# Optimization experiments

Measured on AMD Instinct MI355X. Metric: run time of the kernel, lower is better.

## Reference

```python
import jax, jax.numpy as jnp
from jax import lax
import numpy as np

D_MODEL = 1024
BATCH = 2
SEQ = 8192
DEPTH = 1

CHUNK = 64
N_MEM = 256
HGRN_HEADS = 4
HGRN_DK = 128
HGRN_DV = 128
HGRN_QK = HGRN_HEADS * HGRN_DK
HGRN_WIDTH = HGRN_HEADS * HGRN_DV
SB_HEADS = 8
SB_HEAD_DIM = 64
SB_WIDTH = SB_HEADS * SB_HEAD_DIM
SB_BLOCK = 128
XATTN_HEADS = 4
XATTN_HEAD_DIM = D_MODEL // XATTN_HEADS
D_FF = ((8 * D_MODEL // 3 + 255) // 256) * 256
EPS = 1e-6
IN_SIZES = (HGRN_QK, HGRN_QK, HGRN_WIDTH, HGRN_WIDTH, SB_WIDTH, SB_WIDTH, SB_WIDTH)
IN_OFFSETS = tuple(int(v) for v in np.cumsum(IN_SIZES)[:-1])
D_IN = int(sum(IN_SIZES))


def rms_norm(x, gain):
    xf = x.astype(jnp.float32)
    y = xf * lax.rsqrt(jnp.mean(xf * xf, axis=-1, keepdims=True) + EPS)
    return (y * gain.astype(jnp.float32)).astype(x.dtype)


def hgrn2_mixer(q, f_pre, i, g, lb, norm_gain):
    B, T, _ = q.shape
    nc = T // CHUNK
    f32 = jnp.float32
    lbf = lb.astype(f32)
    q = jax.nn.silu(q.astype(f32))
    f = lbf + (1.0 - lbf) * jax.nn.sigmoid(f_pre.astype(f32))
    k = 1.0 - f
    log_f = jnp.log(f)

    def to_chunks(t, d):
        return t.reshape(B, nc, CHUNK, HGRN_HEADS, d).transpose(1, 0, 3, 2, 4)

    qc = to_chunks(q, HGRN_DK)
    kc = to_chunks(k, HGRN_DK)
    lfc = to_chunks(log_f, HGRN_DK)
    vc = to_chunks(i.astype(f32), HGRN_DV)
    tri = jnp.tril(jnp.ones((CHUNK, CHUNK), dtype=bool))[:, :, None]

    def step(S, xs):
        q_c, k_c, lf_c, v_c = xs
        b = jnp.cumsum(lf_c, axis=-2)
        diff = b[:, :, :, None, :] - b[:, :, None, :, :]
        decay = jnp.where(tri, jnp.exp(jnp.where(tri, diff, 0.0)), 0.0)
        scores = jnp.einsum('bhtd,bhsd,bhtsd->bhts', q_c, k_c, decay)
        o = (jnp.einsum('bhts,bhsv->bhtv', scores, v_c)
             + jnp.einsum('bhtd,bhdv->bhtv', q_c * jnp.exp(b), S))
        b_last = b[:, :, -1:, :]
        S = (jnp.exp(b_last[:, :, 0, :])[..., None] * S
             + jnp.einsum('bhsd,bhsv->bhdv', k_c * jnp.exp(b_last - b), v_c))
        return S, o

    S0 = jnp.zeros((B, HGRN_HEADS, HGRN_DK, HGRN_DV), f32)
    _, o = lax.scan(step, S0, (qc, kc, lfc, vc))
    o = o.transpose(1, 0, 3, 2, 4).reshape(B, T, HGRN_HEADS, HGRN_DV)
    o = rms_norm(o, norm_gain.reshape(HGRN_HEADS, HGRN_DV)).reshape(B, T, HGRN_WIDTH)
    return (o * jax.nn.silu(g.astype(f32))).astype(g.dtype)


def stick_breaking_mixer(q, k, v):
    B, T, _ = q.shape
    f32 = jnp.float32
    nq = T // SB_BLOCK
    scale = SB_HEAD_DIM ** -0.5
    qh = q.astype(f32).reshape(B, T, SB_HEADS, SB_HEAD_DIM).transpose(0, 2, 1, 3)
    kh = k.astype(f32).reshape(B, T, SB_HEADS, SB_HEAD_DIM).transpose(0, 2, 1, 3)
    vh = v.astype(f32).reshape(B, T, SB_HEADS, SB_HEAD_DIM).transpose(0, 2, 1, 3)
    qb = qh.reshape(B, SB_HEADS, nq, SB_BLOCK, SB_HEAD_DIM).transpose(2, 0, 1, 3, 4)
    key_pos = jnp.arange(T)

    def block(args):
        q_blk, blk = args
        z = jnp.einsum('bhqd,bhkd->bhqk', q_blk, kh) * scale
        q_pos = blk * SB_BLOCK + jnp.arange(SB_BLOCK)
        causal = key_pos[None, :] < q_pos[:, None]
        log_rest = jnp.where(causal, jax.nn.log_sigmoid(-z), 0.0)
        between = lax.cumsum(log_rest, axis=3, reverse=True) - log_rest
        log_a = jax.nn.log_sigmoid(z) + between
        a = jnp.where(causal, jnp.exp(log_a), 0.0)
        return jnp.einsum('bhqk,bhkd->bhqd', a, vh)

    o = lax.map(block, (qb, jnp.arange(nq)))
    o = o.transpose(1, 0, 3, 2, 4).reshape(B, T, SB_WIDTH)
    return o.astype(q.dtype)


def cross_attention(h, m, w_q, w_kv, w_o):
    B, T, _ = h.shape
    f32 = jnp.float32
    q = (h @ w_q).reshape(B, T, XATTN_HEADS, XATTN_HEAD_DIM)
    k, v = jnp.split(m @ w_kv, 2, axis=-1)
    k = k.reshape(B, N_MEM, XATTN_HEADS, XATTN_HEAD_DIM)
    v = v.reshape(B, N_MEM, XATTN_HEADS, XATTN_HEAD_DIM)
    s = jnp.einsum('bthd,bnhd->bhtn', q.astype(f32), k.astype(f32)) * (XATTN_HEAD_DIM ** -0.5)
    p = jax.nn.softmax(s, axis=-1)
    o = jnp.einsum('bhtn,bnhd->bthd', p, v.astype(f32)).reshape(B, T, D_MODEL)
    return o.astype(h.dtype) @ w_o


def swiglu(h, w_in, w_out):
    gate, up = jnp.split(h @ w_in, 2, axis=-1)
    return (jax.nn.silu(gate) * up) @ w_out


def setup_inputs(seed: int = 0) -> dict:
    key = jax.random.key(seed)
    ks = jax.random.split(key, 20)

    def w(k, shape, fan_in):
        return jax.random.normal(k, shape, jnp.float32) * fan_in ** -0.5

    def gain(k, shape):
        return 1.0 + 0.02 * jax.random.normal(k, shape, jnp.float32)

    return dict(
        x=jax.random.normal(ks[0], (BATCH, SEQ, D_MODEL), jnp.float32),
        mem=jax.random.normal(ks[1], (BATCH, N_MEM, D_MODEL), jnp.float32),
        g_mix=gain(ks[2], (DEPTH, D_MODEL)),
        w_in=w(ks[3], (DEPTH, D_MODEL, D_IN), D_MODEL),
        lb_table=0.5 * jax.random.normal(ks[4], (DEPTH + 1, HGRN_QK), jnp.float32),
        g_hgrn=gain(ks[5], (DEPTH, HGRN_WIDTH)),
        w_gate=w(ks[6], (DEPTH, D_MODEL, 2 * D_MODEL), D_MODEL),
        w_proj_a=w(ks[7], (DEPTH, HGRN_WIDTH, D_MODEL), HGRN_WIDTH),
        w_proj_b=w(ks[8], (DEPTH, SB_WIDTH, D_MODEL), SB_WIDTH),
        w_out=w(ks[9], (DEPTH, D_MODEL, D_MODEL), D_MODEL),
        g_xattn=gain(ks[10], (DEPTH, D_MODEL)),
        g_mem=gain(ks[11], (DEPTH, D_MODEL)),
        w_xq=w(ks[12], (DEPTH, D_MODEL, D_MODEL), D_MODEL),
        w_xkv=w(ks[13], (DEPTH, D_MODEL, 2 * D_MODEL), D_MODEL),
        w_xo=w(ks[14], (DEPTH, D_MODEL, D_MODEL), D_MODEL),
        g_ffn=gain(ks[15], (DEPTH, D_MODEL)),
        w_ffn_in=w(ks[16], (DEPTH, D_MODEL, 2 * D_FF), D_MODEL),
        w_ffn_out=w(ks[17], (DEPTH, D_FF, D_MODEL), D_FF),
        g_final=gain(ks[18], (D_MODEL,)),
    )


def reference(x, mem, g_mix, w_in, lb_table, g_hgrn, w_gate, w_proj_a, w_proj_b, w_out,
              g_xattn, g_mem, w_xq, w_xkv, w_xo, g_ffn, w_ffn_in, w_ffn_out, g_final):
    lb_all = jnp.cumsum(jax.nn.softmax(lb_table.astype(jnp.float32), axis=0), axis=0)
    for l in range(DEPTH):
        h = rms_norm(x, g_mix[l])
        q_a, f_a, i_a, o_a, q_b, k_b, v_b = jnp.split(h @ w_in[l], IN_OFFSETS, axis=-1)
        y_a = hgrn2_mixer(q_a, f_a, i_a, o_a, lb_all[l], g_hgrn[l])
        y_b = stick_breaking_mixer(q_b, k_b, v_b)
        gate_a, gate_b = jnp.split(jax.nn.sigmoid(h @ w_gate[l]), 2, axis=-1)
        merged = gate_a * (y_a @ w_proj_a[l]) + gate_b * (y_b @ w_proj_b[l])
        x = x + merged @ w_out[l]
        x = x + cross_attention(rms_norm(x, g_xattn[l]), rms_norm(mem, g_mem[l]),
                                w_xq[l], w_xkv[l], w_xo[l])
        x = x + swiglu(rms_norm(x, g_ffn[l]), w_ffn_in[l], w_ffn_out[l])
    return rms_norm(x, g_final)
```

## Files before the change

### kernel.hip

```cpp
#include <hip/hip_runtime.h>
#include <hip/hip_cooperative_groups.h>
#include <cstdio>
#include <cstdint>
namespace cg = cooperative_groups;
namespace pg8 {
#define PG8_LAS __attribute__((address_space(3)))
typedef unsigned short bf16_t;
typedef short bf16x8 __attribute__((ext_vector_type(8)));
typedef float f32x4 __attribute__((ext_vector_type(4)));
typedef unsigned u32x4 __attribute__((ext_vector_type(4)));
constexpr int BM = 256, BK = 64, HALF = 128, HTB = HALF * BK * 2  , STAGE_BYTES = 8 * HTB, NXCD = 8, WGM = 8;

__host__ __device__ __forceinline__ int lds_byte(int r, int c) { const int st = (r >> 4) * 2 + (c >> 5), rr = r & 15, cc = c & 31, ob = rr * 64 + cc * 2; return st * 1024 + (ob ^ (((ob >> 9) & 1) << 5)); }
__host__ __device__ __forceinline__ void stage_rc(int b, int& R, int& C) { const int st = b / 1024, sb = b % 1024, swz = sb ^ (((sb >> 9) & 1) << 5); R = (st >> 1) * 16 + swz / 64; C = (st & 1) * 32 + (swz % 64) / 2; }
__host__ __device__ __forceinline__ int perm32(int rho) { const int n = rho >> 4, i = rho & 15; return 8 * (i >> 2) + 4 * n + (i & 3); }

struct Unit { int pm, pn; };
struct Gemm { const bf16_t* A; const bf16_t* Bt; int M, N, K; };

struct StaticOrder {
    int nM, nN, nwg, G, c;
    __host__ __device__ void init(int M, int N, int G_, int c_) { nM = M / BM; nN = N / BM; nwg = nM * nN; G = G_; c = c_; }
    __host__ __device__ bool next(int i, Unit& u) const {
        const long L = (long)i * G + c; if (L >= nwg) return false;
        int wgid = (int)L; { const int q = nwg / NXCD, r = nwg % NXCD, xcd = wgid % NXCD, off = wgid / NXCD; wgid = (xcd < r ? xcd * (q + 1) : r * (q + 1) + (xcd - r) * q) + off; }
        const int nig = WGM * nN, gid = wgid / nig, fm = gid * WGM, gsz = (nM - fm) < WGM ? (nM - fm) : WGM;
        u.pm = fm + ((wgid % nig) % gsz); u.pn = (wgid % nig) / gsz; return true;
    }
    __device__ __forceinline__ void a_ready(const Unit&) const {}
    __device__ __forceinline__ void done(const Unit&) const {}
};
typedef unsigned u32x2 __attribute__((ext_vector_type(2)));

__device__ __forceinline__ unsigned cvt_pk_bf16(float lo, float hi) { unsigned r; asm volatile("v_cvt_pk_bf16_f32 %0, %1, %2" : "=v"(r) : "v"(lo), "v"(hi)); return r; }
__device__ __forceinline__ float bf2f(unsigned short b) { return __uint_as_float((unsigned)b << 16); }
__device__ __forceinline__ float bflo(unsigned w) { return __uint_as_float(w << 16); }
__device__ __forceinline__ float bfhi(unsigned w) { return __uint_as_float(w & 0xffff0000u); }
__device__ __forceinline__ float fsigmoid(float x) { return __builtin_amdgcn_rcpf(1.f + __expf(-x)); }
__device__ __forceinline__ float fsilu(float x) { return x * fsigmoid(x); }
constexpr float RMS_EPS = 1e-6f;

struct EpiMain {
    static constexpr bool PERM = true, AFTER_DRAIN = false;
    bf16_t *QA, *GA, *QB, *KB, *GATE; float* LF; const float* lbt;
    __device__ __forceinline__ void operator()(const f32x4 (&acc)[2][2][4][2], const Unit& u, int wr, int wc, int fr, int fq) const {
        const int pn = u.pn; const int row0 = u.pm * BM + wr * 64 + fr; const int cin = wc * 32 + 8 * fq;
        if (pn == 2 || pn == 3) {
#pragma unroll
            for (int bj = 0; bj < 2; ++bj) {
                const int col = (pn - 2) * 256 + bj * HALF + cin;
                float lb[8];
#pragma unroll
                for (int e = 0; e < 8; ++e) { const float t0 = lbt[col + e], t1 = lbt[512 + col + e]; lb[e] = 1.f / (1.f + __expf(t1 - t0)); }
#pragma unroll
                for (int ai = 0; ai < 2; ++ai)
#pragma unroll
                    for (int m = 0; m < 4; ++m) {
                        float* p = LF + (size_t)(row0 + ai * HALF + m * 16) * 512 + col;
                        const f32x4 v0 = acc[ai][bj][m][0], v1 = acc[ai][bj][m][1]; f32x4 o0, o1;
#pragma unroll
                        for (int e = 0; e < 4; ++e) { o0[e] = __logf(lb[e] + (1.f - lb[e]) * fsigmoid(v0[e])); o1[e] = __logf(lb[4 + e] + (1.f - lb[4 + e]) * fsigmoid(v1[e])); }
                        *(f32x4*)p = o0; *(f32x4*)(p + 4) = o1;
                    }
            }
            return;
        }
        int mode; bf16_t* O; int ldc, colt;
        if (pn < 2) { mode = 1; O = QA; ldc = 512; colt = pn * 256; }
        else if (pn < 6) { mode = 1; O = GA; ldc = 512; colt = (pn - 4) * 256; }
        else if (pn < 8) { mode = 2; O = QB; ldc = 512; colt = (pn - 6) * 256; }
        else if (pn < 10) { mode = 0; O = KB; ldc = 512; colt = (pn - 8) * 256; }
        else { mode = 3; O = GATE; ldc = 2048; colt = (pn - 10) * 256; }
#pragma unroll
        for (int ai = 0; ai < 2; ++ai)
#pragma unroll
            for (int m = 0; m < 4; ++m) { bf16_t* rowp = O + (size_t)(row0 + ai * HALF + m * 16) * ldc + colt + cin;
#pragma unroll
                for (int bj = 0; bj < 2; ++bj) { f32x4 v0 = acc[ai][bj][m][0], v1 = acc[ai][bj][m][1];
                    if (mode == 1) {
#pragma unroll
                        for (int e = 0; e < 4; ++e) { v0[e] = fsilu(v0[e]); v1[e] = fsilu(v1[e]); } }
                    else if (mode == 2) { v0 = v0 * 0.125f; v1 = v1 * 0.125f; }
                    else if (mode == 3) {
#pragma unroll
                        for (int e = 0; e < 4; ++e) { v0[e] = fsigmoid(v0[e]); v1[e] = fsigmoid(v1[e]); } }
                    u32x4 w; w.x = cvt_pk_bf16(v0[0], v0[1]); w.y = cvt_pk_bf16(v0[2], v0[3]); w.z = cvt_pk_bf16(v1[0], v1[1]); w.w = cvt_pk_bf16(v1[2], v1[3]);
                    *(u32x4*)(rowp + bj * HALF) = w; } }
    }
};
struct EpiStore {
    static constexpr bool PERM = true, AFTER_DRAIN = false;
    bf16_t* O; int ldc;
    __device__ __forceinline__ void operator()(const f32x4 (&acc)[2][2][4][2], const Unit& u, int wr, int wc, int fr, int fq) const {
        const int row0 = u.pm * BM + wr * 64 + fr; const int col0 = u.pn * BM + wc * 32 + 8 * fq;
#pragma unroll
        for (int ai = 0; ai < 2; ++ai)
#pragma unroll
// ... 185 lines not shown
    PG8_BAR;
    if constexpr (Epi::AFTER_DRAIN) { E.fused(acc, cur, wr, wc, fr, fq, lds, wid, lane); S.done(cur); }
#undef PG8_SA
#undef PG8_SB
#undef PG8_STAGE
#undef PG8_LDA
#undef PG8_LDB
#undef PG8_MMA
#undef PG8_WAIT_V
#undef PG8_WAIT_L
#undef PG8_BAR
#undef PG8_SCHED
}
}
#define LAS __attribute__((address_space(3)))
using pg8::bf16_t; using pg8::cvt_pk_bf16; using pg8::bf2f; using pg8::bflo; using pg8::bfhi; using pg8::fsigmoid; using pg8::fsilu; using pg8::RMS_EPS;
typedef short bf16x8 __attribute__((ext_vector_type(8)));
typedef short s16x4 __attribute__((ext_vector_type(4)));
typedef float f32x4 __attribute__((ext_vector_type(4)));
typedef float f32x16 __attribute__((ext_vector_type(16)));
typedef unsigned u32x4 __attribute__((ext_vector_type(4)));
typedef unsigned u32x2 __attribute__((ext_vector_type(2)));
#define MFMA32(a, b, c) __builtin_amdgcn_mfma_f32_32x32x16_bf16((a), (b), (c), 0, 0, 0)
#define MFMA16(a, b, c) __builtin_amdgcn_mfma_f32_16x16x32_bf16((a), (b), (c), 0, 0, 0)
#define DI __device__ __forceinline__
DI int crow(int reg, int h) { return (reg & 3) + 8 * (reg >> 2) + 4 * h; }
DI unsigned short f2bf(float f) { unsigned u = __float_as_uint(f); return (unsigned short)((u + 0x7fffu + ((u >> 16) & 1u)) >> 16); }
DI unsigned pk2(float lo, float hi) { return (unsigned)f2bf(lo) | ((unsigned)f2bf(hi) << 16); }
#define LDS_WAIT() asm volatile("s_waitcnt lgkmcnt(0)" ::: "memory")

#define RLX_AGENT __ATOMIC_RELAXED, __HIP_MEMORY_SCOPE_AGENT
#define XB_TMO      128
#define XB_XCNT(j)  (256  + 64 * (j))
#define XB_XSUB(j)  (1280 + 64 * (j))
#define XB_XGEN(j)  (2304 + 64 * (j))
#define XB_TOP      3328
#define XB_TOPGEN   3392
#define XCD_BAR_WORDS 3456
#define XB_SPIN_CAP (1u << 18)

__device__ __forceinline__ unsigned xb_ld(unsigned* p)              { return __hip_atomic_load(p, __ATOMIC_RELAXED, __HIP_MEMORY_SCOPE_AGENT); }
__device__ __forceinline__ unsigned xb_add(unsigned* p, unsigned v) { return __hip_atomic_fetch_add(p, v, __ATOMIC_RELAXED, __HIP_MEMORY_SCOPE_AGENT); }
__device__ __forceinline__ unsigned xb_xcc_id() { return (unsigned)__builtin_amdgcn_s_getreg((3 << 11) | 20) & 0xFu; }
#define XB_SPIN(cond, bar) do { unsigned _sp = 0; while (cond) { __builtin_amdgcn_s_sleep(1); \
// ... 92 lines not shown
#pragma unroll
    for (int j = 0; j < 4; ++j) { const f32x4 gg = gr[64 * j];
        o8[64 * j] = (unsigned long long)pk2(v[j].x * rstd * gg.x, v[j].y * rstd * gg.y) | ((unsigned long long)pk2(v[j].z * rstd * gg.z, v[j].w * rstd * gg.w) << 32); }
}

DI void hgrn_a_item(LAS unsigned char* lds, int item, const float* LF, const bf16_t* VT, bf16_t* U, float* GAM) {
    const int tid = threadIdx.x, lane = tid & 63, wave = tid >> 6;
    const int bh = item >> 7, c = item & 127, b = bh >> 2, h = bh & 3;
    const size_t row0 = (size_t)b * T + c * 64;
    LAS float* PT = (LAS float*)(lds + 32768);
    LAS bf16_t* KT = (LAS bf16_t*)(lds + 34816);
    const int d = tid & 127, part = tid >> 7;
    float lf[16], bb[16];
#pragma unroll
    for (int j = 0; j < 16; ++j) lf[j] = LF[(row0 + part * 16 + j) * 512 + h * 128 + d];
    float run = 0.f;
#pragma unroll
    for (int j = 0; j < 16; ++j) { run += lf[j]; bb[j] = run; }
    PT[part * 128 + d] = run;
    __syncthreads();
    float off = 0.f, tot = 0.f;
#pragma unroll
    for (int p = 0; p < 4; ++p) { const float v = PT[p * 128 + d]; if (p < part) off += v; tot += v; }
    unsigned pk[8];
#pragma unroll
    for (int j = 0; j < 16; j += 2) { const float k0 = (1.f - __expf(lf[j])) * __expf(tot - (bb[j] + off)), k1 = (1.f - __expf(lf[j + 1])) * __expf(tot - (bb[j + 1] + off)); pk[j >> 1] = cvt_pk_bf16(k0, k1); }
    LAS u32x4* dst = (LAS u32x4*)(KT + d * 72 + part * 16);
    dst[0] = (u32x4){pk[0], pk[1], pk[2], pk[3]}; dst[1] = (u32x4){pk[4], pk[5], pk[6], pk[7]};
    if (part == 0) GAM[(size_t)item * 128 + d] = __expf(tot);
    __syncthreads();
    const int r = lane & 31, hh = lane >> 5, mt = wave >> 1, ntb = (wave & 1) * 2;
    f32x16 acc0, acc1;
#pragma unroll
    for (int i = 0; i < 16; ++i) { acc0[i] = 0.f; acc1[i] = 0.f; }
    const bf16_t* vrow = VT + (size_t)(h * 128 + mt * 32 + r) * M + row0 + 8 * hh;
#pragma unroll
    for (int s = 0; s < 4; ++s) { const bf16x8 a = *(const bf16x8*)(vrow + 16 * s);
        const bf16x8 b0 = *(const LAS bf16x8*)(KT + (ntb * 32 + r) * 72 + 16 * s + 8 * hh), b1 = *(const LAS bf16x8*)(KT + ((ntb + 1) * 32 + r) * 72 + 16 * s + 8 * hh);
        acc0 = MFMA32(a, b0, acc0); acc1 = MFMA32(a, b1, acc1); }
    bf16_t* up = U + (size_t)item * 16384;
#pragma unroll
    for (int i = 0; i < 16; ++i) { const int v = mt * 32 + crow(i, hh); up[v * 128 + ntb * 32 + r] = f2bf(acc0[i]); up[v * 128 + (ntb + 1) * 32 + r] = f2bf(acc1[i]); }
    __syncthreads();
}
DI void hgrn_scan(bf16_t* U, bf16_t* SD, const float* GAM, int G) {
    const int tid = threadIdx.x;
    if (tid >= 256) return;
    for (int e = blockIdx.x * 256 + tid; e < 65536; e += G * 256) {
        const int bh = e >> 13, rem = e & 8191;
        float s0 = 0.f, s1 = 0.f;
        unsigned* up = (unsigned*)(U + (size_t)bh * 128 * 16384) + rem; unsigned* sp = (unsigned*)(SD + (size_t)bh * 128 * 16384) + rem;
        const float* gp = GAM + (size_t)bh * 128 * 128 + ((rem * 2) & 127);
        for (int c0 = 0; c0 < 128; c0 += 8) {
            unsigned uu[8]; float g0[8], g1[8];
#pragma unroll
            for (int j = 0; j < 8; ++j) { uu[j] = up[(size_t)(c0 + j) * 8192]; g0[j] = gp[(c0 + j) * 128]; g1[j] = gp[(c0 + j) * 128 + 1]; }
#pragma unroll
            for (int j = 0; j < 8; ++j) { sp[(size_t)(c0 + j) * 8192] = pk2(s0, s1); s0 = g0[j] * s0 + bflo(uu[j]); s1 = g1[j] * s1 + bfhi(uu[j]); }
// ... 2 lines not shown
}
DI void hgrn_e_item(LAS unsigned char* lds, int item, const float* LF, const bf16_t* QA, const bf16_t* GA, const bf16_t* VT, const bf16_t* SST, const float* g_hgrn, bf16_t* YA) {
    const int tid = threadIdx.x, lane = tid & 63, wave = tid >> 6;
    const int bh = item >> 7, c = item & 127, b = bh >> 2, h = bh & 3;
    const size_t row0 = (size_t)b * T + c * 64;
    LAS float* PT = (LAS float*)(lds + 32768);
    LAS bf16_t* QT = (LAS bf16_t*)(lds + 34816);
    LAS bf16_t* QD = (LAS bf16_t*)(lds + 52224);
    LAS bf16_t* KD = (LAS bf16_t*)(lds + 69632);
    LAS bf16_t* SC = (LAS bf16_t*)(lds + 113152);
    LAS float* SSQ = (LAS float*)(lds + 122368);
    const int d = tid & 127, part = tid >> 7;
    float lf[16], bb[16];
#pragma unroll
    for (int j = 0; j < 16; ++j) lf[j] = LF[(row0 + part * 16 + j) * 512 + h * 128 + d];
    float run = 0.f;
#pragma unroll
    for (int j = 0; j < 16; ++j) { run += lf[j]; bb[j] = run; }
    PT[part * 128 + d] = run;
    for (int u = tid; u < 2304; u += NTHR) ((LAS unsigned*)SC)[u] = 0u;
    __syncthreads();
    const float B1 = PT[d], B2 = B1 + PT[128 + d], B3 = B2 + PT[256 + d];
    const float off = part == 0 ? 0.f : (part == 1 ? B1 : (part == 2 ? B2 : B3));
#pragma unroll
    for (int j = 0; j < 16; ++j) {
        const int t = part * 16 + j; const float bt = bb[j] + off;
        const float q = bf2f(QA[(row0 + t) * 512 + h * 128 + d]);
        QT[t * 136 + d] = f2bf(q * __expf(bt)); QD[t * 136 + d] = f2bf(q * __expf(bb[j]));
        const float k = 1.f - __expf(lf[j]);
#pragma unroll
        for (int ip = 0; ip < 4; ++ip) if (ip >= part) { const float beta = ip == 0 ? 0.f : (ip == 1 ? B1 : (ip == 2 ? B2 : B3));
            KD[(8 * ip * (ip + 1) + t) * 136 + d] = f2bf(k * __expf(beta - bt)); }
    }
    __syncthreads();
    for (int tile = wave; tile < 10; tile += 8) {
        const int i = tile >= 6 ? 3 : (tile >= 3 ? 2 : (tile >= 1 ? 1 : 0)), j = tile - (i * (i + 1)) / 2, base = 8 * i * (i + 1);
        const int r16 = lane & 15, q4 = lane >> 4;
        f32x4 sc = {0.f, 0.f, 0.f, 0.f};
#pragma unroll
        for (int s = 0; s < 4; ++s) { const bf16x8 a = *(const LAS bf16x8*)(QD + (16 * i + r16) * 136 + 32 * s + 8 * q4), bq = *(const LAS bf16x8*)(KD + (base + 16 * j + r16) * 136 + 32 * s + 8 * q4);
            sc = MFMA16(a, bq, sc); }
#pragma unroll
        for (int jj = 0; jj < 4; ++jj) { const int tl = 4 * q4 + jj; const bool ok = (j < i) || (r16 <= tl); SC[(16 * i + tl) * 72 + 16 * j + r16] = ok ? f2bf(sc[jj]) : (unsigned short)0; }
    }
    __syncthreads();
    const int mt = wave >> 2, nt = wave & 3, r = lane & 31, hh = lane >> 5;
    f32x16 o;
#pragma unroll
    for (int i = 0; i < 16; ++i) o[i] = 0.f;
    const bf16_t* sst = SST + (size_t)item * 16384 + (32 * nt + r) * 128 + 8 * hh;
#pragma unroll
    for (int s = 0; s < 8; ++s) { const bf16x8 a = *(const LAS bf16x8*)(QT + (32 * mt + r) * 136 + 16 * s + 8 * hh); const bf16x8 bs = *(const bf16x8*)(sst + 16 * s); o = MFMA32(a, bs, o); }
    const bf16_t* vt = VT + (size_t)(h * 128 + 32 * nt + r) * M + row0 + 8 * hh;
#pragma unroll
    for (int s = 0; s < 4; ++s) { const bf16x8 a = *(const LAS bf16x8*)(SC + (32 * mt + r) * 72 + 16 * s + 8 * hh); const bf16x8 bv = *(const bf16x8*)(vt + 16 * s); o = MFMA32(a, bv, o); }
#pragma unroll
    for (int i = 0; i < 16; ++i) { float s = o[i] * o[i];
        s += __shfl_xor(s, 1); s += __shfl_xor(s, 2); s += __shfl_xor(s, 4); s += __shfl_xor(s, 8); s += __shfl_xor(s, 16);
        if (r == 0) SSQ[(32 * mt + crow(i, hh)) * 4 + nt] = s; }
    __syncthreads();
    const int v = 32 * nt + r; const float gh = g_hgrn[h * 128 + v];
#pragma unroll
    for (int i = 0; i < 16; ++i) { const int t = 32 * mt + crow(i, hh);
        const float ss = (SSQ[t * 4] + SSQ[t * 4 + 1]) + (SSQ[t * 4 + 2] + SSQ[t * 4 + 3]); const float rstd = rsqrtf(ss * (1.f / 128.f) + RMS_EPS);
        const size_t off2 = (row0 + t) * 512 + h * 128 + v;
        YA[off2] = f2bf(o[i] * rstd * gh * bf2f(GA[off2])); }
    __syncthreads();
}
DI void sb_wave_item(LAS unsigned char* wl, int wi, const bf16_t* QB, const bf16_t* KB, const bf16_t* VT, bf16_t* YB) {
    const int lane = threadIdx.x & 63, r = lane & 31, hh = lane >> 5;
    const int b = wi >> 11, h = (wi >> 8) & 7, qb = wi & 255, t0 = qb * 32;
    const size_t rowb = (size_t)b * T;
    bf16x8 qf[4];
    { const bf16_t* qp = QB + (rowb + t0 + r) * 512 + h * 64 + 8 * hh;
#pragma unroll
      for (int s = 0; s < 4; ++s) qf[s] = *(const bf16x8*)(qp + 16 * s); }
    f32x16 o0, o1;
#pragma unroll
    for (int i = 0; i < 16; ++i) { o0[i] = 0.f; o1[i] = 0.f; }
    float carry = 0.f;
    const bf16_t* vt0 = VT + (size_t)(512 + h * 64 + r) * M + rowb + 4 * hh; const bf16_t* vt1 = vt0 + (size_t)32 * M;
    for (int kt = qb; kt >= 0; --kt) {
        const int key0 = kt * 32;
        const bf16_t* kp = KB + (rowb + key0 + r) * 512 + h * 64 + 8 * hh;
        f32x16 z;
#pragma unroll
        for (int i = 0; i < 16; ++i) z[i] = 0.f;
#pragma unroll
        for (int s = 0; s < 4; ++s) z = MFMA32(*(const bf16x8*)(kp + 16 * s), qf[s], z);
        s16x4 va0[2][2], va1[2][2];
#pragma unroll
        for (int s = 0; s < 2; ++s)
#pragma unroll
            for (int hf = 0; hf < 2; ++hf) { va0[s][hf] = *(const s16x4*)(vt0 + key0 + 16 * s + 8 * hf); va1[s][hf] = *(const s16x4*)(vt1 + key0 + 16 * s + 8 * hf); }
        const bool diag = (kt == qb);
        float sp[16];
#pragma unroll
        for (int i = 0; i < 16; ++i) { const float zi = z[i]; const bool valid = !diag || (crow(i, hh) < r);
            const float spv = fmaxf(zi, 0.f) + __logf(1.f + __expf(-fabsf(zi))); sp[i] = valid ? spv : 0.f; }
        float Gs[4], PG[4];
#pragma unroll
        for (int g = 0; g < 4; ++g) { Gs[g] = (sp[4 * g] + sp[4 * g + 1]) + (sp[4 * g + 2] + sp[4 * g + 3]); PG[g] = __shfl_xor(Gs[g], 32); }
        float R[4]; R[3] = 0.f; R[2] = Gs[3] + PG[3]; R[1] = R[2] + (Gs[2] + PG[2]); R[0] = R[1] + (Gs[1] + PG[1]);
        const float tot = R[0] + (Gs[0] + PG[0]);
        float av[16];
#pragma unroll
        for (int g = 0; g < 4; ++g) { const float after = carry + R[g] + (hh == 0 ? PG[g] : 0.f);
            float ins = 0.f;
#pragma unroll
            for (int e = 3; e >= 0; --e) { const int i = 4 * g + e; ins += sp[i]; const bool valid = !diag || (crow(i, hh) < r);
                av[i] = valid ? __expf(z[i] - (after + ins)) : 0.f; } }
        carry += tot;
        u32x4 p0, p1;
        p0.x = cvt_pk_bf16(av[0], av[1]); p0.y = cvt_pk_bf16(av[2], av[3]); p0.z = cvt_pk_bf16(av[4], av[5]); p0.w = cvt_pk_bf16(av[6], av[7]);
        p1.x = cvt_pk_bf16(av[8], av[9]); p1.y = cvt_pk_bf16(av[10], av[11]); p1.z = cvt_pk_bf16(av[12], av[13]); p1.w = cvt_pk_bf16(av[14], av[15]);
        const bf16x8 pb0 = __builtin_bit_cast(bf16x8, p0), pb1 = __builtin_bit_cast(bf16x8, p1);
        o0 = MFMA32(__builtin_shufflevector(va0[0][0], va0[0][1], 0, 1, 2, 3, 4, 5, 6, 7), pb0, o0);
        o0 = MFMA32(__builtin_shufflevector(va0[1][0], va0[1][1], 0, 1, 2, 3, 4, 5, 6, 7), pb1, o0);
        o1 = MFMA32(__builtin_shufflevector(va1[0][0], va1[0][1], 0, 1, 2, 3, 4, 5, 6, 7), pb0, o1);
        o1 = MFMA32(__builtin_shufflevector(va1[1][0], va1[1][1], 0, 1, 2, 3, 4, 5, 6, 7), pb1, o1);
        if (__all(carry > 104.f)) break;
    }
    LAS bf16_t* OL = (LAS bf16_t*)wl;
#pragma unroll
    for (int i = 0; i < 16; ++i) { OL[r * 72 + crow(i, hh)] = f2bf(o0[i]); OL[r * 72 + 32 + crow(i, hh)] = f2bf(o1[i]); }
    LDS_WAIT();
    { const int row = lane >> 1, half = lane & 1; bf16_t* gp = YB + (rowb + t0 + row) * 512 + h * 64 + half * 32;
#pragma unroll
      for (int k = 0; k < 4; ++k) *(u32x4*)(gp + 8 * k) = *(const LAS u32x4*)(OL + row * 72 + half * 32 + 8 * k); }
    LDS_WAIT();
}
DI void xattn_item(LAS unsigned char* lds, int item, const bf16_t* XQ, const bf16_t* MK, const bf16_t* MVT, bf16_t* XO) {
    const int tid = threadIdx.x, lane = tid & 63, wave = tid >> 6, r = lane & 31, hh = lane >> 5;
    const int b = item >> 7, h = (item >> 5) & 3, tile = item & 31;
    const size_t rowq = (size_t)b * T + tile * 256 + wave * 32;
    constexpr int RS = 528;
// ... 29 lines not shown
            for (int s = 0; s < 16; ++s) { acc = MFMA32(*(const LAS bf16x8*)(buf + (32 * m2 + r) * RS + (16 * s + 8 * hh) * 2), qf[s], acc); if ((s & 3) == 3) __builtin_amdgcn_sched_barrier(0); }
            S[m2] = acc;
        }
        XA_WRITE(ch + 1);
        float mx = -3.0e38f;
#pragma unroll
        for (int mt = 0; mt < 2; ++mt)
#pragma unroll
            for (int i = 0; i < 16; ++i) mx = fmaxf(mx, S[mt][i]);
        mx = fmaxf(mx, __shfl_xor(mx, 32));
        float sum = 0.f;
#pragma unroll
        for (int mt = 0; mt < 2; ++mt) {
            float p[16];
#pragma unroll
            for (int i = 0; i < 16; ++i) { p[i] = __expf(S[mt][i] - mx); sum += p[i]; }
            u32x4 p0, p1;
            p0.x = cvt_pk_bf16(p[0], p[1]); p0.y = cvt_pk_bf16(p[2], p[3]); p0.z = cvt_pk_bf16(p[4], p[5]); p0.w = cvt_pk_bf16(p[6], p[7]);
            p1.x = cvt_pk_bf16(p[8], p[9]); p1.y = cvt_pk_bf16(p[10], p[11]); p1.z = cvt_pk_bf16(p[12], p[13]); p1.w = cvt_pk_bf16(p[14], p[15]);
            P[2 * ch + mt][0] = __builtin_bit_cast(bf16x8, p0); P[2 * ch + mt][1] = __builtin_bit_cast(bf16x8, p1);
        }
        sum += __shfl_xor(sum, 32);
        mh[ch] = mx; sh[ch] = sum;
        __syncthreads();
    }
    const float mfin = fmaxf(fmaxf(mh[0], mh[1]), fmaxf(mh[2], mh[3]));
    float fq[4]; float den = 0.f;
#pragma unroll
    for (int q = 0; q < 4; ++q) { fq[q] = __expf(mh[q] - mfin); den += fq[q] * sh[q]; }
    const float inv = 1.f / den;
#pragma unroll
    for (int q = 0; q < 4; ++q) fq[q] *= inv;
#pragma unroll 1
    for (int ch = 4; ch < 8; ++ch) {
        if (ch < 7) XA_LOADV(ch + 1);
        const LAS unsigned char* buf = ring + (ch & 1) * 33792;
#pragma unroll 1
        for (int d2 = 0; d2 < 2; ++d2) {
            f32x16 O[4];
#pragma unroll
            for (int q = 0; q < 4; ++q)
#pragma unroll
                for (int i = 0; i < 16; ++i) O[q][i] = 0.f;
#pragma unroll
// ... 11 lines not shown
        LDS_WAIT();
        { const int row = lane >> 1, half = lane & 1; bf16_t* gp = XO + (rowq + row) * 1024 + h * 256 + 64 * (ch - 4) + half * 32;
#pragma unroll
          for (int k = 0; k < 4; ++k) *(u32x4*)(gp + 8 * k) = *(const LAS u32x4*)(OL + row * 72 + half * 32 + 8 * k); }
        LDS_WAIT();
        if (ch < 7) XA_WRITE(ch + 1);
        __syncthreads();
    }
#undef XA_LOAD
#undef XA_LOADV
#undef XA_WRITE
}

constexpr int NPHASE = 13;
struct Args { const float* in[19]; float* out; unsigned char* ws; int ph_lo, ph_hi, probe, pad; };
#ifndef MK_ONE_LAUNCH
#define MK_ONE_LAUNCH 1
#endif

__global__ void __launch_bounds__(NTHR, 2) fwd_kernel(Args args) {
    extern __shared__ __attribute__((aligned(16))) unsigned char lds_raw[];
    LAS unsigned char* lds = (LAS unsigned char*)lds_raw;
    const int tid = threadIdx.x, lane = tid & 63, wave = __builtin_amdgcn_readfirstlane(tid >> 6);
    const int G = gridDim.x, bx = blockIdx.x;
    unsigned char* ws = args.ws; unsigned char* dob = (unsigned char*)args.out;
    const float* x = args.in[0]; const float* mem = args.in[1]; const float* g_mix = args.in[2]; const float* w_in = args.in[3]; const float* lb_table = args.in[4];
    const float* g_hgrn = args.in[5]; const float* w_gate = args.in[6]; const float* w_pa = args.in[7]; const float* w_pb = args.in[8]; const float* w_out = args.in[9];
    const float* g_xattn = args.in[10]; const float* g_mem = args.in[11]; const float* w_xq = args.in[12]; const float* w_xkv = args.in[13]; const float* w_xo = args.in[14];
    const float* g_ffn = args.in[15]; const float* w_ffn_in = args.in[16]; const float* w_ffn_out = args.in[17]; const float* g_final = args.in[18];
    float* ROWSS1 = (float*)(ws + WS_ROWSS1); float* ROWSS2 = (float*)(ws + WS_ROWSS2); float* ROWSS3 = (float*)(ws + WS_ROWSS3);
// ... 53 lines not shown
        { pg8::Gemm g{H1, WMAIN, M, 4608, 1024}; pg8::StaticOrder S; S.init(M, 4608, G, bx);
          pg8::EpiMain E{QA, GA, QB, KB, GATE, LF, lb_table};
          pg8::gemm_phase<pg8::EpiMain, pg8::StaticOrder, true, true>(lds, g, S, E); }
        { pg8::Gemm g{WSWAP, H1, 1024, M, 1024}; pg8::StaticOrder S; S.init(1024, M, G, bx);
          pg8::EpiStore E{VT, M};
          pg8::gemm_phase<pg8::EpiStore, pg8::StaticOrder, true, true>(lds, g, S, E); }
        { pg8::Gemm g{MEMN, WXK, BATCH * NMEM, 1024, 1024}; pg8::StaticOrder S; S.init(BATCH * NMEM, 1024, G, (bx + G - (128 % G)) % G);
          pg8::EpiStore E{MK, 1024};
          pg8::gemm_phase<pg8::EpiStore, pg8::StaticOrder, true, true>(lds, g, S, E); }
        { pg8::Gemm g{WXV, MEMN, 1024, BATCH * NMEM, 1024}; pg8::StaticOrder S; S.init(1024, BATCH * NMEM, G, (bx + G - (136 % G)) % G);
          pg8::EpiStore E{MVT, BATCH * NMEM};
          pg8::gemm_phase<pg8::EpiStore, pg8::StaticOrder, true, true>(lds, g, S, E); }
    }
    SEAM(1);
    if (IN(2)) {
        for (int item = bx; item < 1024; item += G) hgrn_a_item(lds, item, LF, VT, U, GAM);
        for (int wi = bx * NWAVES + wave; wi < 4096; wi += G * NWAVES) sb_wave_item(lds + wave * 4608, wi, QB, KB, VT, YB);
    }
    SEAM(2);
    if (IN(3)) hgrn_scan(U, pr ? (bf16_t*)(dob + 32 * MiB) : U, GAM, G);
    SEAM(3);
    if (IN(4)) { for (int item = bx; item < 1024; item += G) hgrn_e_item(lds, item, LF, QA, GA, VT, U, g_hgrn, YA); }
    SEAM(4);
    if (IN(5)) {
        { pg8::Gemm g{YA, WA, M, 1024, 512}; pg8::StaticOrder S; S.init(M, 1024, G, bx);
          pg8::EpiGate E{GATE, nullptr, T1};
          pg8::gemm_phase<pg8::EpiGate, pg8::StaticOrder, true, true>(lds, g, S, E); }
        { pg8::Gemm g{YB, WB, M, 1024, 512}; pg8::StaticOrder S; S.init(M, 1024, G, bx);
          pg8::EpiGate E{GATE + 1024, T1, MERGED};
          pg8::gemm_phase<pg8::EpiGate, pg8::StaticOrder, true, true>(lds, g, S, E); }
    }
    SEAM(5);
// ... 49 lines not shown
        fprintf(stderr, "kernel_launch: grid %d (cus %d x %d)\n", grid, cus, per_cu);
    }
    if (grid < 0) return;
    hipMemsetAsync((char*)d_ws, 0, CTL_ZERO_BYTES, stream);
    Args a{};
    for (int i = 0; i < 19; ++i) a.in[i] = (const float*)d_in[i];
    a.out = (float*)d_out; a.ws = (unsigned char*)d_ws;
#if MK_ONE_LAUNCH
    a.ph_lo = 0; a.ph_hi = NPHASE;
    void* kargs[] = {&a};
    hipError_t e = hipLaunchCooperativeKernel((const void*)fwd_kernel, dim3(grid), dim3(NTHR), kargs, LDS_BYTES, stream);
    if (e != hipSuccess) fprintf(stderr, "cooperative launch failed: %s (grid %d)\n", hipGetErrorString(e), grid);
#else
    for (int p = 0; p < NPHASE; ++p) { a.ph_lo = p; a.ph_hi = p + 1; hipLaunchKernelGGL(fwd_kernel, dim3(grid), dim3(NTHR), LDS_BYTES, stream, a);
#ifdef PROBE_MASK
        if ((PROBE_MASK >> p) & 1) { a.probe = 1; for (int rr = 0; rr < PROBE_REP; ++rr) hipLaunchKernelGGL(fwd_kernel, dim3(grid), dim3(NTHR), LDS_BYTES, stream, a); a.probe = 0; }
#endif
    }
#endif
}
```

Before: 1.051 ms.

## Use native exp2/log, prefetch global operands, vectorize HGRN prep, and double-buffer stick-breaking loads

Replaces __expf/__logf with direct v_exp/v_log builtins plus scale factors, and folds log2(e) into the stick-breaking Q scale so that inner loop can call exp2 and log2 directly. The HGRN A and E items now issue their global loads of V, state, Q and gate before the first barrier. The E item's per-element decay computation becomes an 8-wide vectorized pass that reads cumulative sums from LDS. The stick-breaking loop prefetches the next key block's K/V tiles into registers, and the early-exit carry threshold is raised to stay consistent with base-2 units. It also adds probe hooks to skip sub-phases for timing experiments; these are off by default. The costs are higher register pressure from the prefetched fragments and some change in numerical behaviour from the approximate transcendentals.

```diff
diff --git a/kernel.hip b/kernel.hip
--- a/kernel.hip
+++ b/kernel.hip
@@ -36,7 +36,9 @@
 __device__ __forceinline__ float bf2f(unsigned short b) { return __uint_as_float((unsigned)b << 16); }
 __device__ __forceinline__ float bflo(unsigned w) { return __uint_as_float(w << 16); }
 __device__ __forceinline__ float bfhi(unsigned w) { return __uint_as_float(w & 0xffff0000u); }
-__device__ __forceinline__ float fsigmoid(float x) { return __builtin_amdgcn_rcpf(1.f + __expf(-x)); }
+__device__ __forceinline__ float fexp(float x) { return __builtin_amdgcn_exp2f(x * 1.4426950408889634f); }
+__device__ __forceinline__ float flog(float x) { return __builtin_amdgcn_logf(x) * 0.6931471805599453f; }
+__device__ __forceinline__ float fsigmoid(float x) { return __builtin_amdgcn_rcpf(1.f + __builtin_amdgcn_exp2f(x * -1.4426950408889634f)); }
 __device__ __forceinline__ float fsilu(float x) { return x * fsigmoid(x); }
 constexpr float RMS_EPS = 1e-6f;
 
@@ -51,7 +53,7 @@
                 const int col = (pn - 2) * 256 + bj * HALF + cin;
                 float lb[8];
 #pragma unroll
-                for (int e = 0; e < 8; ++e) { const float t0 = lbt[col + e], t1 = lbt[512 + col + e]; lb[e] = 1.f / (1.f + __expf(t1 - t0)); }
+                for (int e = 0; e < 8; ++e) { const float t0 = lbt[col + e], t1 = lbt[512 + col + e]; lb[e] = 1.f / (1.f + fexp(t1 - t0)); }
 #pragma unroll
                 for (int ai = 0; ai < 2; ++ai)
 #pragma unroll
@@ -59,7 +61,7 @@
                         float* p = LF + (size_t)(row0 + ai * HALF + m * 16) * 512 + col;
                         const f32x4 v0 = acc[ai][bj][m][0], v1 = acc[ai][bj][m][1]; f32x4 o0, o1;
 #pragma unroll
-                        for (int e = 0; e < 4; ++e) { o0[e] = __logf(lb[e] + (1.f - lb[e]) * fsigmoid(v0[e])); o1[e] = __logf(lb[4 + e] + (1.f - lb[4 + e]) * fsigmoid(v1[e])); }
+                        for (int e = 0; e < 4; ++e) { o0[e] = flog(lb[e] + (1.f - lb[e]) * fsigmoid(v0[e])); o1[e] = flog(lb[4 + e] + (1.f - lb[4 + e]) * fsigmoid(v1[e])); }
                         *(f32x4*)p = o0; *(f32x4*)(p + 4) = o1;
                     }
             }
@@ -80,7 +82,7 @@
                     if (mode == 1) {
 #pragma unroll
                         for (int e = 0; e < 4; ++e) { v0[e] = fsilu(v0[e]); v1[e] = fsilu(v1[e]); } }
-                    else if (mode == 2) { v0 = v0 * 0.125f; v1 = v1 * 0.125f; }
+                    else if (mode == 2) { v0 = v0 * (0.125f * 1.4426950408889634f); v1 = v1 * (0.125f * 1.4426950408889634f); }
                     else if (mode == 3) {
 #pragma unroll
                         for (int e = 0; e < 4; ++e) { v0[e] = fsigmoid(v0[e]); v1[e] = fsigmoid(v1[e]); } }
@@ -296,7 +298,7 @@
 }
 }
 #define LAS __attribute__((address_space(3)))
-using pg8::bf16_t; using pg8::cvt_pk_bf16; using pg8::bf2f; using pg8::bflo; using pg8::bfhi; using pg8::fsigmoid; using pg8::fsilu; using pg8::RMS_EPS;
+using pg8::bf16_t; using pg8::cvt_pk_bf16; using pg8::bf2f; using pg8::bflo; using pg8::bfhi; using pg8::fsigmoid; using pg8::fexp; using pg8::flog; using pg8::fsilu; using pg8::RMS_EPS;
 typedef short bf16x8 __attribute__((ext_vector_type(8)));
 typedef short s16x4 __attribute__((ext_vector_type(4)));
 typedef float f32x4 __attribute__((ext_vector_type(4)));
@@ -310,6 +312,7 @@
 DI unsigned short f2bf(float f) { unsigned u = __float_as_uint(f); return (unsigned short)((u + 0x7fffu + ((u >> 16) & 1u)) >> 16); }
 DI unsigned pk2(float lo, float hi) { return (unsigned)f2bf(lo) | ((unsigned)f2bf(hi) << 16); }
 #define LDS_WAIT() asm volatile("s_waitcnt lgkmcnt(0)" ::: "memory")
+#define BARL() do { asm volatile("s_waitcnt lgkmcnt(0)" ::: "memory"); __builtin_amdgcn_s_barrier(); asm volatile("" ::: "memory"); } while (0)
 
 #define RLX_AGENT __ATOMIC_RELAXED, __HIP_MEMORY_SCOPE_AGENT
 #define XB_TMO      128
@@ -432,34 +435,37 @@
     float lf[16], bb[16];
 #pragma unroll
     for (int j = 0; j < 16; ++j) lf[j] = LF[(row0 + part * 16 + j) * 512 + h * 128 + d];
+    const int r = lane & 31, hh = lane >> 5, mt = wave >> 1, ntb = (wave & 1) * 2;
+    bf16x8 vfr[4];
+    { const bf16_t* vrow = VT + (size_t)(h * 128 + mt * 32 + r) * M + row0 + 8 * hh;
+#pragma unroll
+      for (int s = 0; s < 4; ++s) vfr[s] = *(const bf16x8*)(vrow + 16 * s); }
     float run = 0.f;
 #pragma unroll
     for (int j = 0; j < 16; ++j) { run += lf[j]; bb[j] = run; }
     PT[part * 128 + d] = run;
-    __syncthreads();
+    BARL();
     float off = 0.f, tot = 0.f;
 #pragma unroll
     for (int p = 0; p < 4; ++p) { const float v = PT[p * 128 + d]; if (p < part) off += v; tot += v; }
     unsigned pk[8];
 #pragma unroll
-    for (int j = 0; j < 16; j += 2) { const float k0 = (1.f - __expf(lf[j])) * __expf(tot - (bb[j] + off)), k1 = (1.f - __expf(lf[j + 1])) * __expf(tot - (bb[j + 1] + off)); pk[j >> 1] = cvt_pk_bf16(k0, k1); }
+    for (int j = 0; j < 16; j += 2) { const float k0 = (1.f - fexp(lf[j])) * fexp(tot - (bb[j] + off)), k1 = (1.f - fexp(lf[j + 1])) * fexp(tot - (bb[j + 1] + off)); pk[j >> 1] = cvt_pk_bf16(k0, k1); }
     LAS u32x4* dst = (LAS u32x4*)(KT + d * 72 + part * 16);
     dst[0] = (u32x4){pk[0], pk[1], pk[2], pk[3]}; dst[1] = (u32x4){pk[4], pk[5], pk[6], pk[7]};
-    if (part == 0) GAM[(size_t)item * 128 + d] = __expf(tot);
-    __syncthreads();
-    const int r = lane & 31, hh = lane >> 5, mt = wave >> 1, ntb = (wave & 1) * 2;
+    if (part == 0) GAM[(size_t)item * 128 + d] = fexp(tot);
+    BARL();
     f32x16 acc0, acc1;
 #pragma unroll
     for (int i = 0; i < 16; ++i) { acc0[i] = 0.f; acc1[i] = 0.f; }
-    const bf16_t* vrow = VT + (size_t)(h * 128 + mt * 32 + r) * M + row0 + 8 * hh;
-#pragma unroll
-    for (int s = 0; s < 4; ++s) { const bf16x8 a = *(const bf16x8*)(vrow + 16 * s);
+#pragma unroll
+    for (int s = 0; s < 4; ++s) { const bf16x8 a = vfr[s];
         const bf16x8 b0 = *(const LAS bf16x8*)(KT + (ntb * 32 + r) * 72 + 16 * s + 8 * hh), b1 = *(const LAS bf16x8*)(KT + ((ntb + 1) * 32 + r) * 72 + 16 * s + 8 * hh);
         acc0 = MFMA32(a, b0, acc0); acc1 = MFMA32(a, b1, acc1); }
     bf16_t* up = U + (size_t)item * 16384;
 #pragma unroll
     for (int i = 0; i < 16; ++i) { const int v = mt * 32 + crow(i, hh); up[v * 128 + ntb * 32 + r] = f2bf(acc0[i]); up[v * 128 + (ntb + 1) * 32 + r] = f2bf(acc1[i]); }
-    __syncthreads();
+    BARL();
 }
 DI void hgrn_scan(bf16_t* U, bf16_t* SD, const float* GAM, int G) {
     const int tid = threadIdx.x;
@@ -492,25 +498,64 @@
     float lf[16], bb[16];
 #pragma unroll
     for (int j = 0; j < 16; ++j) lf[j] = LF[(row0 + part * 16 + j) * 512 + h * 128 + d];
+    const int mt = wave >> 2, nt = wave & 3, r = lane & 31, hh = lane >> 5;
+    u32x4 qraw2[2];
+#pragma unroll
+    for (int w = 0; w < 2; ++w) { const int wi = tid + NTHR * w; qraw2[w] = *(const u32x4*)(QA + (row0 + (wi >> 4)) * 512 + h * 128 + 8 * (wi & 15)); }
+    bf16x8 sfr[8], vfr[4];
+    { const bf16_t* sst = SST + (size_t)item * 16384 + (32 * nt + r) * 128 + 8 * hh;
+#pragma unroll
+      for (int s = 0; s < 8; ++s) sfr[s] = *(const bf16x8*)(sst + 16 * s);
+      const bf16_t* vt = VT + (size_t)(h * 128 + 32 * nt + r) * M + row0 + 8 * hh;
+#pragma unroll
+      for (int s = 0; s < 4; ++s) vfr[s] = *(const bf16x8*)(vt + 16 * s); }
+    unsigned short gav[16];
+#pragma unroll
+    for (int i = 0; i < 16; ++i) gav[i] = GA[(row0 + 32 * mt + crow(i, hh)) * 512 + h * 128 + 32 * nt + r];
+    const float gh = g_hgrn[h * 128 + 32 * nt + r];
     float run = 0.f;
 #pragma unroll
     for (int j = 0; j < 16; ++j) { run += lf[j]; bb[j] = run; }
     PT[part * 128 + d] = run;
     for (int u = tid; u < 2304; u += NTHR) ((LAS unsigned*)SC)[u] = 0u;
-    __syncthreads();
-    const float B1 = PT[d], B2 = B1 + PT[128 + d], B3 = B2 + PT[256 + d];
-    const float off = part == 0 ? 0.f : (part == 1 ? B1 : (part == 2 ? B2 : B3));
-#pragma unroll
-    for (int j = 0; j < 16; ++j) {
-        const int t = part * 16 + j; const float bt = bb[j] + off;
-        const float q = bf2f(QA[(row0 + t) * 512 + h * 128 + d]);
-        QT[t * 136 + d] = f2bf(q * __expf(bt)); QD[t * 136 + d] = f2bf(q * __expf(bb[j]));
-        const float k = 1.f - __expf(lf[j]);
-#pragma unroll
-        for (int ip = 0; ip < 4; ++ip) if (ip >= part) { const float beta = ip == 0 ? 0.f : (ip == 1 ? B1 : (ip == 2 ? B2 : B3));
-            KD[(8 * ip * (ip + 1) + t) * 136 + d] = f2bf(k * __expf(beta - bt)); }
-    }
-    __syncthreads();
+    LAS float* Bf = (LAS float*)lds;
+#pragma unroll
+    for (int j = 0; j < 16; ++j) Bf[(part * 16 + j) * 128 + d] = bb[j];
+    BARL();
+#pragma unroll
+    for (int w = 0; w < 2; ++w) {
+        const int wi = tid + NTHR * w, t = wi >> 4, dg = wi & 15, pt = t >> 4, d0 = 8 * dg;
+        float bbv[8], lfv[8], B1v[8], B2v[8], B3v[8];
+        { const f32x4 a0 = *(const LAS f32x4*)(Bf + t * 128 + d0), a1 = *(const LAS f32x4*)(Bf + t * 128 + d0 + 4);
+#pragma unroll
+          for (int e = 0; e < 4; ++e) { bbv[e] = a0[e]; bbv[4 + e] = a1[e]; } }
+        if (t & 15) { const f32x4 a0 = *(const LAS f32x4*)(Bf + (t - 1) * 128 + d0), a1 = *(const LAS f32x4*)(Bf + (t - 1) * 128 + d0 + 4);
+#pragma unroll
+          for (int e = 0; e < 4; ++e) { lfv[e] = bbv[e] - a0[e]; lfv[4 + e] = bbv[4 + e] - a1[e]; } }
+        else {
+#pragma unroll
+          for (int e = 0; e < 8; ++e) lfv[e] = bbv[e]; }
+        { const f32x4 p0 = *(const LAS f32x4*)(PT + d0), p1 = *(const LAS f32x4*)(PT + d0 + 4), q0 = *(const LAS f32x4*)(PT + 128 + d0), q1 = *(const LAS f32x4*)(PT + 128 + d0 + 4),
+                      r0 = *(const LAS f32x4*)(PT + 256 + d0), r1 = *(const LAS f32x4*)(PT + 256 + d0 + 4);
+#pragma unroll
+          for (int e = 0; e < 4; ++e) { B1v[e] = p0[e]; B1v[4 + e] = p1[e]; B2v[e] = p0[e] + q0[e]; B2v[4 + e] = p1[e] + q1[e]; B3v[e] = B2v[e] + r0[e]; B3v[4 + e] = B2v[4 + e] + r1[e]; } }
+        const u32x4 qraw = qraw2[w];
+        const float qv[8] = { bflo(qraw.x), bfhi(qraw.x), bflo(qraw.y), bfhi(qraw.y), bflo(qraw.z), bfhi(qraw.z), bflo(qraw.w), bfhi(qraw.w) };
+        float o1[8], o2[8], kv[8], btv[8];
+#pragma unroll
+        for (int e = 0; e < 8; ++e) { const float off = pt == 0 ? 0.f : (pt == 1 ? B1v[e] : (pt == 2 ? B2v[e] : B3v[e])); btv[e] = bbv[e] + off;
+            o1[e] = qv[e] * fexp(btv[e]); o2[e] = qv[e] * fexp(bbv[e]); kv[e] = 1.f - fexp(lfv[e]); }
+        *(LAS u32x4*)(QT + t * 136 + d0) = (u32x4){cvt_pk_bf16(o1[0], o1[1]), cvt_pk_bf16(o1[2], o1[3]), cvt_pk_bf16(o1[4], o1[5]), cvt_pk_bf16(o1[6], o1[7])};
+        *(LAS u32x4*)(QD + t * 136 + d0) = (u32x4){cvt_pk_bf16(o2[0], o2[1]), cvt_pk_bf16(o2[2], o2[3]), cvt_pk_bf16(o2[4], o2[5]), cvt_pk_bf16(o2[6], o2[7])};
+#pragma unroll
+        for (int ip = 0; ip < 4; ++ip) if (ip >= pt) {
+            float kd[8];
+#pragma unroll
+            for (int e = 0; e < 8; ++e) { const float beta = ip == 0 ? 0.f : (ip == 1 ? B1v[e] : (ip == 2 ? B2v[e] : B3v[e])); kd[e] = kv[e] * fexp(beta - btv[e]); }
+            *(LAS u32x4*)(KD + (8 * ip * (ip + 1) + t) * 136 + d0) = (u32x4){cvt_pk_bf16(kd[0], kd[1]), cvt_pk_bf16(kd[2], kd[3]), cvt_pk_bf16(kd[4], kd[5]), cvt_pk_bf16(kd[6], kd[7])};
+        }
+    }
+    BARL();
     for (int tile = wave; tile < 10; tile += 8) {
         const int i = tile >= 6 ? 3 : (tile >= 3 ? 2 : (tile >= 1 ? 1 : 0)), j = tile - (i * (i + 1)) / 2, base = 8 * i * (i + 1);
         const int r16 = lane & 15, q4 = lane >> 4;
@@ -521,29 +566,26 @@
 #pragma unroll
         for (int jj = 0; jj < 4; ++jj) { const int tl = 4 * q4 + jj; const bool ok = (j < i) || (r16 <= tl); SC[(16 * i + tl) * 72 + 16 * j + r16] = ok ? f2bf(sc[jj]) : (unsigned short)0; }
     }
-    __syncthreads();
-    const int mt = wave >> 2, nt = wave & 3, r = lane & 31, hh = lane >> 5;
+    BARL();
     f32x16 o;
 #pragma unroll
     for (int i = 0; i < 16; ++i) o[i] = 0.f;
-    const bf16_t* sst = SST + (size_t)item * 16384 + (32 * nt + r) * 128 + 8 * hh;
-#pragma unroll
-    for (int s = 0; s < 8; ++s) { const bf16x8 a = *(const LAS bf16x8*)(QT + (32 * mt + r) * 136 + 16 * s + 8 * hh); const bf16x8 bs = *(const bf16x8*)(sst + 16 * s); o = MFMA32(a, bs, o); }
-    const bf16_t* vt = VT + (size_t)(h * 128 + 32 * nt + r) * M + row0 + 8 * hh;
-#pragma unroll
-    for (int s = 0; s < 4; ++s) { const bf16x8 a = *(const LAS bf16x8*)(SC + (32 * mt + r) * 72 + 16 * s + 8 * hh); const bf16x8 bv = *(const bf16x8*)(vt + 16 * s); o = MFMA32(a, bv, o); }
+#pragma unroll
+    for (int s = 0; s < 8; ++s) { const bf16x8 a = *(const LAS bf16x8*)(QT + (32 * mt + r) * 136 + 16 * s + 8 * hh); o = MFMA32(a, sfr[s], o); }
+#pragma unroll
+    for (int s = 0; s < 4; ++s) { const bf16x8 a = *(const LAS bf16x8*)(SC + (32 * mt + r) * 72 + 16 * s + 8 * hh); o = MFMA32(a, vfr[s], o); }
 #pragma unroll
     for (int i = 0; i < 16; ++i) { float s = o[i] * o[i];
         s += __shfl_xor(s, 1); s += __shfl_xor(s, 2); s += __shfl_xor(s, 4); s += __shfl_xor(s, 8); s += __shfl_xor(s, 16);
         if (r == 0) SSQ[(32 * mt + crow(i, hh)) * 4 + nt] = s; }
-    __syncthreads();
-    const int v = 32 * nt + r; const float gh = g_hgrn[h * 128 + v];
+    BARL();
+    const int v = 32 * nt + r;
 #pragma unroll
     for (int i = 0; i < 16; ++i) { const int t = 32 * mt + crow(i, hh);
         const float ss = (SSQ[t * 4] + SSQ[t * 4 + 1]) + (SSQ[t * 4 + 2] + SSQ[t * 4 + 3]); const float rstd = rsqrtf(ss * (1.f / 128.f) + RMS_EPS);
         const size_t off2 = (row0 + t) * 512 + h * 128 + v;
-        YA[off2] = f2bf(o[i] * rstd * gh * bf2f(GA[off2])); }
-    __syncthreads();
+        YA[off2] = f2bf(o[i] * rstd * gh * bf2f(gav[i])); }
+    BARL();
 }
 DI void sb_wave_item(LAS unsigned char* wl, int wi, const bf16_t* QB, const bf16_t* KB, const bf16_t* VT, bf16_t* YB) {
     const int lane = threadIdx.x & 63, r = lane & 31, hh = lane >> 5;
@@ -558,24 +600,34 @@
     for (int i = 0; i < 16; ++i) { o0[i] = 0.f; o1[i] = 0.f; }
     float carry = 0.f;
     const bf16_t* vt0 = VT + (size_t)(512 + h * 64 + r) * M + rowb + 4 * hh; const bf16_t* vt1 = vt0 + (size_t)32 * M;
+    bf16x8 kc[4]; s16x4 va0[2][2], va1[2][2];
+    { const bf16_t* kp = KB + (rowb + t0 + r) * 512 + h * 64 + 8 * hh;
+#pragma unroll
+      for (int s = 0; s < 4; ++s) kc[s] = *(const bf16x8*)(kp + 16 * s);
+#pragma unroll
+      for (int s = 0; s < 2; ++s)
+#pragma unroll
+        for (int hf = 0; hf < 2; ++hf) { va0[s][hf] = *(const s16x4*)(vt0 + t0 + 16 * s + 8 * hf); va1[s][hf] = *(const s16x4*)(vt1 + t0 + 16 * s + 8 * hf); } }
     for (int kt = qb; kt >= 0; --kt) {
-        const int key0 = kt * 32;
-        const bf16_t* kp = KB + (rowb + key0 + r) * 512 + h * 64 + 8 * hh;
+        const int keyn = (kt > 0 ? kt - 1 : 0) * 32;
+        bf16x8 kn[4]; s16x4 vn0[2][2], vn1[2][2];
+        { const bf16_t* kp = KB + (rowb + keyn + r) * 512 + h * 64 + 8 * hh;
+#pragma unroll
+          for (int s = 0; s < 4; ++s) kn[s] = *(const bf16x8*)(kp + 16 * s);
+#pragma unroll
+          for (int s = 0; s < 2; ++s)
+#pragma unroll
+            for (int hf = 0; hf < 2; ++hf) { vn0[s][hf] = *(const s16x4*)(vt0 + keyn + 16 * s + 8 * hf); vn1[s][hf] = *(const s16x4*)(vt1 + keyn + 16 * s + 8 * hf); } }
         f32x16 z;
 #pragma unroll
         for (int i = 0; i < 16; ++i) z[i] = 0.f;
 #pragma unroll
-        for (int s = 0; s < 4; ++s) z = MFMA32(*(const bf16x8*)(kp + 16 * s), qf[s], z);
-        s16x4 va0[2][2], va1[2][2];
-#pragma unroll
-        for (int s = 0; s < 2; ++s)
-#pragma unroll
-            for (int hf = 0; hf < 2; ++hf) { va0[s][hf] = *(const s16x4*)(vt0 + key0 + 16 * s + 8 * hf); va1[s][hf] = *(const s16x4*)(vt1 + key0 + 16 * s + 8 * hf); }
+        for (int s = 0; s < 4; ++s) z = MFMA32(kc[s], qf[s], z);
         const bool diag = (kt == qb);
         float sp[16];
 #pragma unroll
         for (int i = 0; i < 16; ++i) { const float zi = z[i]; const bool valid = !diag || (crow(i, hh) < r);
-            const float spv = fmaxf(zi, 0.f) + __logf(1.f + __expf(-fabsf(zi))); sp[i] = valid ? spv : 0.f; }
+            const float spv = fmaxf(zi, 0.f) + __builtin_amdgcn_logf(1.f + __builtin_amdgcn_exp2f(-fabsf(zi))); sp[i] = valid ? spv : 0.f; }
         float Gs[4], PG[4];
 #pragma unroll
         for (int g = 0; g < 4; ++g) { Gs[g] = (sp[4 * g] + sp[4 * g + 1]) + (sp[4 * g + 2] + sp[4 * g + 3]); PG[g] = __shfl_xor(Gs[g], 32); }
@@ -587,7 +639,7 @@
             float ins = 0.f;
 #pragma unroll
             for (int e = 3; e >= 0; --e) { const int i = 4 * g + e; ins += sp[i]; const bool valid = !diag || (crow(i, hh) < r);
-                av[i] = valid ? __expf(z[i] - (after + ins)) : 0.f; } }
+                av[i] = valid ? __builtin_amdgcn_exp2f(z[i] - (after + ins)) : 0.f; } }
         carry += tot;
         u32x4 p0, p1;
         p0.x = cvt_pk_bf16(av[0], av[1]); p0.y = cvt_pk_bf16(av[2], av[3]); p0.z = cvt_pk_bf16(av[4], av[5]); p0.w = cvt_pk_bf16(av[6], av[7]);
@@ -597,7 +649,13 @@
         o0 = MFMA32(__builtin_shufflevector(va0[1][0], va0[1][1], 0, 1, 2, 3, 4, 5, 6, 7), pb1, o0);
         o1 = MFMA32(__builtin_shufflevector(va1[0][0], va1[0][1], 0, 1, 2, 3, 4, 5, 6, 7), pb0, o1);
         o1 = MFMA32(__builtin_shufflevector(va1[1][0], va1[1][1], 0, 1, 2, 3, 4, 5, 6, 7), pb1, o1);
-        if (__all(carry > 104.f)) break;
+        if (__all(carry > 127.f)) break;
+#pragma unroll
+        for (int s = 0; s < 4; ++s) kc[s] = kn[s];
+#pragma unroll
+        for (int s = 0; s < 2; ++s)
+#pragma unroll
+            for (int hf = 0; hf < 2; ++hf) { va0[s][hf] = vn0[s][hf]; va1[s][hf] = vn1[s][hf]; }
     }
     LAS bf16_t* OL = (LAS bf16_t*)wl;
 #pragma unroll
@@ -657,7 +715,7 @@
         for (int mt = 0; mt < 2; ++mt) {
             float p[16];
 #pragma unroll
-            for (int i = 0; i < 16; ++i) { p[i] = __expf(S[mt][i] - mx); sum += p[i]; }
+            for (int i = 0; i < 16; ++i) { p[i] = fexp(S[mt][i] - mx); sum += p[i]; }
             u32x4 p0, p1;
             p0.x = cvt_pk_bf16(p[0], p[1]); p0.y = cvt_pk_bf16(p[2], p[3]); p0.z = cvt_pk_bf16(p[4], p[5]); p0.w = cvt_pk_bf16(p[6], p[7]);
             p1.x = cvt_pk_bf16(p[8], p[9]); p1.y = cvt_pk_bf16(p[10], p[11]); p1.z = cvt_pk_bf16(p[12], p[13]); p1.w = cvt_pk_bf16(p[14], p[15]);
@@ -670,7 +728,7 @@
     const float mfin = fmaxf(fmaxf(mh[0], mh[1]), fmaxf(mh[2], mh[3]));
     float fq[4]; float den = 0.f;
 #pragma unroll
-    for (int q = 0; q < 4; ++q) { fq[q] = __expf(mh[q] - mfin); den += fq[q] * sh[q]; }
+    for (int q = 0; q < 4; ++q) { fq[q] = fexp(mh[q] - mfin); den += fq[q] * sh[q]; }
     const float inv = 1.f / den;
 #pragma unroll
     for (int q = 0; q < 4; ++q) fq[q] *= inv;
@@ -712,6 +770,9 @@
 
 constexpr int NPHASE = 13;
 struct Args { const float* in[19]; float* out; unsigned char* ws; int ph_lo, ph_hi, probe, pad; };
+#ifndef PROBE_VAL
+#define PROBE_VAL 1
+#endif
 #ifndef MK_ONE_LAUNCH
 #define MK_ONE_LAUNCH 1
 #endif
@@ -795,8 +856,8 @@
     }
     SEAM(1);
     if (IN(2)) {
-        for (int item = bx; item < 1024; item += G) hgrn_a_item(lds, item, LF, VT, U, GAM);
-        for (int wi = bx * NWAVES + wave; wi < 4096; wi += G * NWAVES) sb_wave_item(lds + wave * 4608, wi, QB, KB, VT, YB);
+        if (args.probe != 3) for (int item = bx; item < 1024; item += G) hgrn_a_item(lds, item, LF, VT, U, GAM);
+        if (args.probe != 2) for (int wi = bx * NWAVES + wave; wi < 4096; wi += G * NWAVES) sb_wave_item(lds + wave * 4608, wi, QB, KB, VT, YB);
     }
     SEAM(2);
     if (IN(3)) hgrn_scan(U, pr ? (bf16_t*)(dob + 32 * MiB) : U, GAM, G);
@@ -876,7 +937,7 @@
 #else
     for (int p = 0; p < NPHASE; ++p) { a.ph_lo = p; a.ph_hi = p + 1; hipLaunchKernelGGL(fwd_kernel, dim3(grid), dim3(NTHR), LDS_BYTES, stream, a);
 #ifdef PROBE_MASK
-        if ((PROBE_MASK >> p) & 1) { a.probe = 1; for (int rr = 0; rr < PROBE_REP; ++rr) hipLaunchKernelGGL(fwd_kernel, dim3(grid), dim3(NTHR), LDS_BYTES, stream, a); a.probe = 0; }
+        if ((PROBE_MASK >> p) & 1) { a.probe = PROBE_VAL; for (int rr = 0; rr < PROBE_REP; ++rr) hipLaunchKernelGGL(fwd_kernel, dim3(grid), dim3(NTHR), LDS_BYTES, stream, a); a.probe = 0; }
 #endif
     }
 #endif
```

After: 999.4 us. 4.9% less time.
